# Optimization experiments

Hardware: AMD Instinct MI355X
Metric: run time of the kernel (lower is better)

## Reference

```python
"""One inference step of a hybrid diffusion / flow-matching backbone (4 interleaved layers).

Layer pattern: layer l uses token mixer (l mod 2): even layers = bidirectional gated linear
attention (GLA, chunked, low-rank data-dependent decay), odd layers = grouped-query softmax
attention with QK-norm and 2-D axial rotary positions on latent tokens. Each layer is a single
adaLN-modulated pre-RMSNorm sub-layer whose branch carries a SiLU gate path (Mamba-block style).
Context tokens are an un-noised prefix of the same trunk: modulated by c_ctx, they read only context.
Latent tokens read context through cached context keys/values (attention layers) and by starting
each directional scan from that direction's final context state (GLA layers).

Inputs:
  x_prompt  (BATCH, SEQ, D_MODEL)            context tokens of new requests (group i)
  x_sample  (DEC_BATCH, DEC_SEQ, D_MODEL)    noisy latent tokens, grid of width GRID_W (group ii)
  state_gla (DEC_BATCH, N_GLA, 2, GLA_HEADS, GLA_DK, GLA_DV)   final context scan states [fwd, bwd]
  cache_k   (DEC_BATCH, N_ATT, PAST_LEN, ATT_KV_HEADS, HEAD_DIM) context keys (QK-normed, no rotary)
  cache_v   (DEC_BATCH, N_ATT, PAST_LEN, ATT_KV_HEADS, HEAD_DIM) context values
  c         (DEC_BATCH, D_MODEL)             conditioning vector of each denoising request
  c_ctx     (D_MODEL,)                       learned constant conditioning of context tokens
  + weights.
Output tuple (y_prompt, y_sample, state_gla_new, cache_k_new, cache_v_new):
  y_prompt      (BATCH, SEQ, D_MODEL)
  y_sample      (DEC_BATCH, DEC_SEQ, D_MODEL)
  state_gla_new (BATCH, N_GLA, 2, GLA_HEADS, GLA_DK, GLA_DV)
  cache_k_new   (BATCH, N_ATT, SEQ, ATT_KV_HEADS, HEAD_DIM)
  cache_v_new   (BATCH, N_ATT, SEQ, ATT_KV_HEADS, HEAD_DIM)
"""
import jax, jax.numpy as jnp
from jax import lax

D_MODEL = 1024
BATCH = 16
SEQ = 256
DEPTH = 4
DEC_BATCH = 4
DEC_SEQ = 1024
PAST_LEN = 256

GRID_W = 64
N_MIXERS = 2
N_GLA = (DEPTH + 1) // 2
N_ATT = DEPTH // 2
GLA_HEADS = 4
GLA_DK = D_MODEL // 2 // GLA_HEADS
GLA_DV = D_MODEL // GLA_HEADS
GLA_RANK = 16
GLA_TAU = 16.0
GLA_CHUNK = 64
GLA_QD = GLA_HEADS * GLA_DK
GLA_VD = GLA_HEADS * GLA_DV
GLA_IN = 2 * GLA_QD + 2 * GLA_VD
HEAD_DIM = 128
ATT_HEADS = D_MODEL // HEAD_DIM
ATT_KV_HEADS = ATT_HEADS // 4
ATT_QD = ATT_HEADS * HEAD_DIM
ATT_KD = ATT_KV_HEADS * HEAD_DIM
ATT_IN = 2 * ATT_QD + 2 * ATT_KD
Q_BLOCK = 128
ROPE_THETA = 10000.0
EPS = 1e-6


def rms_norm(x, g):
    xf = x.astype(jnp.float32)
    y = xf * lax.rsqrt(jnp.mean(xf * xf, axis=-1, keepdims=True) + EPS)
    return (y * g.astype(jnp.float32)).astype(x.dtype)


def rope_2d(x):
    T = x.shape[1]
    rows = T // GRID_W
    row = jnp.repeat(jnp.arange(rows), GRID_W)
    col = jnp.tile(jnp.arange(GRID_W), rows)
    half = HEAD_DIM // 2
    nf = half // 2
    freqs = ROPE_THETA ** (-jnp.arange(nf, dtype=jnp.float32) / nf)

    def rot(seg, pos):
        ang = pos.astype(jnp.float32)[:, None] * freqs[None, :]
        cos = jnp.cos(ang)[None, :, None, :]
        sin = jnp.sin(ang)[None, :, None, :]
        a, b = seg[..., :nf], seg[..., nf:]
        return jnp.concatenate([a * cos - b * sin, b * cos + a * sin], axis=-1)

    xf = x.astype(jnp.float32)
    out = jnp.concatenate([rot(xf[..., :half], row), rot(xf[..., half:], col)], axis=-1)
    return out.astype(x.dtype)


def to_chunks(a):
    B, T, H, d = a.shape
    return a.reshape(B, T // GLA_CHUNK, GLA_CHUNK, H, d).transpose(1, 0, 3, 2, 4)


def gla_chunked(q, k, v, logg, s0):
    B, T, H, _ = q.shape
    qc, kc, vc, gc = (to_chunks(a.astype(jnp.float32)) for a in (q, k, v, logg))
    mask = jnp.tril(jnp.ones((GLA_CHUNK, GLA_CHUNK), dtype=bool))

    def step(S, inp):
        qi, ki, vi, gi = inp
        b = jnp.cumsum(gi, axis=2)
        b_last = b[:, :, -1:, :]
        qe = qi * jnp.exp(b)
        ke = ki * jnp.exp(-b)
        a = jnp.where(mask, jnp.einsum("bhtk,bhsk->bhts", qe, ke), 0.0)
        o = jnp.einsum("bhts,bhsv->bhtv", a, vi) + jnp.einsum("bhtk,bhkv->bhtv", qe, S)
        S = jnp.exp(b_last[:, :, 0, :])[..., None] * S + jnp.einsum(
            "bhsk,bhsv->bhkv", ki * jnp.exp(b_last - b), vi)
        return S, o

    S, o = lax.scan(step, s0.astype(jnp.float32), (qc, kc, vc, gc))
    o = o.transpose(1, 0, 3, 2, 4).reshape(B, T, H, -1)
    return o, S


def gla_mixer(h, w_in, wa1, wa2, ba, onorm, w_out, s0):
    B, T, _ = h.shape
    proj = h @ w_in
    q, k, v, gate = jnp.split(proj, [GLA_QD, 2 * GLA_QD, 2 * GLA_QD + GLA_VD], axis=-1)
    q = q.reshape(B, T, GLA_HEADS, GLA_DK) * (GLA_DK ** -0.5)
    k = k.reshape(B, T, GLA_HEADS, GLA_DK)
    v = v.reshape(B, T, GLA_HEADS, GLA_DV)

    def decay(d):
        z = ((h @ wa1[d]) @ wa2[d] + ba[d]).astype(jnp.float32)
        return (jax.nn.log_sigmoid(z) / GLA_TAU).reshape(B, T, GLA_HEADS, GLA_DK)

    flip = lambda a: a[:, ::-1]
    o_f, s_f = gla_chunked(q, k, v, decay(0), s0[:, 0])
    o_b, s_b = gla_chunked(flip(q), flip(k), flip(v), flip(decay(1)), s0[:, 1])
    o = rms_norm(o_f + flip(o_b), onorm).reshape(B, T, GLA_VD).astype(h.dtype)
    y = (o * jax.nn.silu(gate)) @ w_out
    return y, jnp.stack([s_f, s_b], axis=1).astype(h.dtype)


def attn_project(h, w_in, qn, kn):
    B, T, _ = h.shape
    proj = h @ w_in
    q, k, v, gate = jnp.split(proj, [ATT_QD, ATT_QD + ATT_KD, ATT_QD + 2 * ATT_KD], axis=-1)
    q = rms_norm(q.reshape(B, T, ATT_HEADS, HEAD_DIM), qn)
    k = rms_norm(k.reshape(B, T, ATT_KV_HEADS, HEAD_DIM), kn)
    v = v.reshape(B, T, ATT_KV_HEADS, HEAD_DIM)
    return q, k, v, gate


def attend_blocks(q, keys, vals):
    B, T = q.shape[0], q.shape[1]
    G = ATT_HEADS // ATT_KV_HEADS
    nb = T // Q_BLOCK
    qb = q.reshape(B, nb, Q_BLOCK, ATT_KV_HEADS, G, HEAD_DIM).transpose(1, 0, 2, 3, 4, 5)
    scale = HEAD_DIM ** -0.5

    def one(qblk):
        s = jnp.einsum("bqhgd,bkhd->bhgqk", qblk, keys).astype(jnp.float32) * scale
        p = jax.nn.softmax(s, axis=-1).astype(vals.dtype)
        return jnp.einsum("bhgqk,bkhd->bqhgd", p, vals)

    o = lax.map(one, qb)
    return o.transpose(1, 0, 2, 3, 4, 5).reshape(B, T, ATT_QD)


def split_mod(mod):
    return jnp.split(mod, 3, axis=-1)


def setup_inputs(seed: int = 0) -> dict:
    key = jax.random.key(seed)
    ks = jax.random.split(key, 24)
    f32 = jnp.float32
    nrm = lambda k, shape, s: jax.random.normal(k, shape, f32) * s
    return {
        "x_prompt": nrm(ks[0], (BATCH, SEQ, D_MODEL), 1.0),
        "x_sample": nrm(ks[1], (DEC_BATCH, DEC_SEQ, D_MODEL), 1.0),
        "state_gla": nrm(ks[2], (DEC_BATCH, N_GLA, 2, GLA_HEADS, GLA_DK, GLA_DV), 1.0),
        "cache_k": nrm(ks[3], (DEC_BATCH, N_ATT, PAST_LEN, ATT_KV_HEADS, HEAD_DIM), 1.0),
        "cache_v": nrm(ks[4], (DEC_BATCH, N_ATT, PAST_LEN, ATT_KV_HEADS, HEAD_DIM), 1.0),
        "c": nrm(ks[5], (DEC_BATCH, D_MODEL), 1.0),
        "c_ctx": nrm(ks[6], (D_MODEL,), 1.0),
        "norm_g": 1.0 + nrm(ks[7], (DEPTH, D_MODEL), 0.1),
        "w_ada": nrm(ks[8], (DEPTH, D_MODEL, 3 * D_MODEL), 0.5 * D_MODEL ** -0.5),
        "b_ada": nrm(ks[9], (DEPTH, 3 * D_MODEL), 0.02),
        "gla_w_in": nrm(ks[10], (N_GLA, D_MODEL, GLA_IN), D_MODEL ** -0.5),
        "gla_wa1": nrm(ks[11], (N_GLA, 2, D_MODEL, GLA_RANK), D_MODEL ** -0.5),
        "gla_wa2": nrm(ks[12], (N_GLA, 2, GLA_RANK, GLA_QD), GLA_RANK ** -0.5),
        "gla_ba": nrm(ks[13], (N_GLA, 2, GLA_QD), 0.1),
        "gla_onorm": 1.0 + nrm(ks[14], (N_GLA, GLA_DV), 0.1),
        "gla_w_out": nrm(ks[15], (N_GLA, GLA_VD, D_MODEL), GLA_VD ** -0.5),
        "att_w_in": nrm(ks[16], (N_ATT, D_MODEL, ATT_IN), D_MODEL ** -0.5),
        "att_qnorm": 1.0 + nrm(ks[17], (N_ATT, HEAD_DIM), 0.1),
        "att_knorm": 1.0 + nrm(ks[18], (N_ATT, HEAD_DIM), 0.1),
        "att_w_out": nrm(ks[19], (N_ATT, ATT_QD, D_MODEL), ATT_QD ** -0.5),
    }


def reference(x_prompt, x_sample, state_gla, cache_k, cache_v, c, c_ctx, norm_g, w_ada, b_ada,
              gla_w_in, gla_wa1, gla_wa2, gla_ba, gla_onorm, gla_w_out,
              att_w_in, att_qnorm, att_knorm, att_w_out):
    xp, xs = x_prompt, x_sample
    Bp = xp.shape[0]
    gla_states, ctx_keys, ctx_vals = [], [], []
    for l in range(DEPTH):
        i = l // N_MIXERS
        mod_p = (jax.nn.silu(c_ctx) @ w_ada[l] + b_ada[l])[None, None, :]
        mod_s = (jax.nn.silu(c) @ w_ada[l] + b_ada[l])[:, None, :]
        sh_p, sc_p, gt_p = split_mod(mod_p)
        sh_s, sc_s, gt_s = split_mod(mod_s)
        hp = rms_norm(xp, norm_g[l]) * (1.0 + sc_p) + sh_p
        hs = rms_norm(xs, norm_g[l]) * (1.0 + sc_s) + sh_s
        if l % N_MIXERS == 0:
            s_zero = jnp.zeros((Bp, 2, GLA_HEADS, GLA_DK, GLA_DV), xp.dtype)
            out_p, st = gla_mixer(hp, gla_w_in[i], gla_wa1[i], gla_wa2[i], gla_ba[i],
                                  gla_onorm[i], gla_w_out[i], s_zero)
            out_s, _ = gla_mixer(hs, gla_w_in[i], gla_wa1[i], gla_wa2[i], gla_ba[i],
                                 gla_onorm[i], gla_w_out[i], state_gla[:, i])
            gla_states.append(st)
        else:
            qp, kp, vp, gp = attn_project(hp, att_w_in[i], att_qnorm[i], att_knorm[i])
            out_p = (attend_blocks(qp, kp, vp) * jax.nn.silu(gp)) @ att_w_out[i]
            ctx_keys.append(kp)
            ctx_vals.append(vp)
            qs, ks_, vs, gs = attn_project(hs, att_w_in[i], att_qnorm[i], att_knorm[i])
            qs = rope_2d(qs)
            ks_ = rope_2d(ks_)
            keys = jnp.concatenate([ks_, cache_k[:, i].astype(ks_.dtype)], axis=1)
            vals = jnp.concatenate([vs, cache_v[:, i].astype(vs.dtype)], axis=1)
            out_s = (attend_blocks(qs, keys, vals) * jax.nn.silu(gs)) @ att_w_out[i]
        xp = xp + gt_p * out_p
        xs = xs + gt_s * out_s
    state_gla_new = jnp.stack(gla_states, axis=1)
    cache_k_new = jnp.stack(ctx_keys, axis=1)
    cache_v_new = jnp.stack(ctx_vals, axis=1)
    return (xp, xs, state_gla_new, cache_k_new, cache_v_new)
```

## Files before the change

### kernel.hip

```cpp
#include <hip/hip_runtime.h>
#include <hip/hip_cooperative_groups.h>
#include <stdint.h>
#include <stdio.h>
namespace cg = cooperative_groups;

typedef unsigned short bfr;
using bf16x8 = __attribute__((ext_vector_type(8))) short;
using bf16x4 = __attribute__((ext_vector_type(4))) short;
using f32x16 = __attribute__((ext_vector_type(16))) float;
using f32x4 = __attribute__((ext_vector_type(4))) float;
#define DI __device__ __forceinline__
#define MFMA32(a, b, c) __builtin_amdgcn_mfma_f32_32x32x16_bf16((a), (b), (c), 0, 0, 0)

constexpr int NTOK = 8192;
constexpr int DM = 1024;
constexpr int NPT = 4096;
constexpr float EPSN = 1e-6f;
constexpr int GLA_NPAD = 3200;
constexpr int ATT_N = 2560;

constexpr size_t OFF_WT_GLA_IN = 0;
constexpr size_t OFF_WT_GLA_OUT = OFF_WT_GLA_IN + 2ull * GLA_NPAD * 1024 * 2;
constexpr size_t OFF_WT_ATT_IN = OFF_WT_GLA_OUT + 2ull * 1024 * 1024 * 2;
constexpr size_t OFF_WT_ATT_OUT = OFF_WT_ATT_IN + 2ull * ATT_N * 1024 * 2;
constexpr size_t OFF_MOD = OFF_WT_ATT_OUT + 2ull * 1024 * 1024 * 2;
constexpr size_t OFF_ROPE = OFF_MOD + 4ull * 5 * 3072 * 4;
constexpr size_t OFF_H = OFF_ROPE + 2ull * 64 * 32 * 4;
constexpr size_t OFF_PROJ = OFF_H + (size_t)NTOK * 1024 * 2;
constexpr size_t OFF_TBUF = OFF_PROJ + (size_t)NTOK * 3072 * 2;
constexpr size_t OFF_QE = OFF_TBUF + (size_t)NTOK * 32 * 4;
constexpr size_t OFF_KDT = OFF_QE + 2ull * NTOK * 512 * 2;
constexpr size_t OFF_ABUF = OFF_KDT + 2ull * NTOK * 512 * 2;
constexpr size_t OFF_ELAST = OFF_ABUF + 1024ull * 64 * 64 * 2;
constexpr size_t OFF_O = OFF_ELAST + 1024ull * 128 * 4;
constexpr size_t OFF_U = OFF_O + 2ull * NTOK * 1024 * 2;
constexpr size_t OFF_KS = OFF_U + (size_t)NTOK * 1024 * 2;
constexpr size_t OFF_VST = OFF_KS + 2ull * 4 * 1280 * 256 * 2;
constexpr size_t OFF_BAR = OFF_VST + 2ull * 4 * 1280 * 256 * 2;
constexpr size_t WS_END = OFF_BAR + 3456 * 4;
constexpr size_t PJ_GQ = 0;
constexpr size_t PJ_GK = (size_t)NTOK * 512 * 2;
constexpr size_t PJ_GG = (size_t)NTOK * 1024 * 2;
constexpr size_t PJ_GVT = (size_t)NTOK * 2048 * 2;
constexpr size_t PJ_AQ = 0;
constexpr size_t PJ_AG = (size_t)NTOK * 1024 * 2;
constexpr size_t PJ_AKP = (size_t)NTOK * 2048 * 2;
constexpr size_t PJ_AVPT = PJ_AKP + 4096ull * 256 * 2;

constexpr size_t OUT_STATE = 2ull * 4096 * 1024;
constexpr size_t OUT_CK = OUT_STATE + 16ull * 2 * 2 * 4 * 128 * 256;
constexpr size_t OUT_CV = OUT_CK + 16ull * 2 * 256 * 2 * 128;

constexpr int SMEM_BYTES = 73728;

struct Params {
  const float* in[20];
  float* out;
  unsigned char* ws;
  int never;
  int pad;
};
enum { I_XP = 0, I_XS, I_STATE, I_CK, I_CV, I_C, I_CCTX, I_NORMG, I_WADA, I_BADA, I_GWIN, I_GWA1, I_GWA2, I_GBA,
       I_GONORM, I_GWOUT, I_AWIN, I_AQN, I_AKN, I_AWOUT };

DI bfr f2bf(float x) {
  unsigned u = __float_as_uint(x);
  u += 0x7fffu + ((u >> 16) & 1u);
  return (bfr)(u >> 16);
}
DI float bf2f(bfr b) { return __uint_as_float(((unsigned)b) << 16); }
DI unsigned pack2(float a, float b) { return (unsigned)f2bf(a) | ((unsigned)f2bf(b) << 16); }
DI int crow(int reg, int h) { return (reg & 3) + 8 * (reg >> 2) + 4 * h; }
DI float siluf(float x) { return x / (1.f + __expf(-x)); }
DI int modrow(int row) { return row < NPT ? 0 : 1 + ((row - NPT) >> 10); }
DI const float* xrow_ptr(const Params& p, int l, int row) {
  if (l == 0) return row < NPT ? p.in[I_XP] + (size_t)row * DM : p.in[I_XS] + (size_t)(row - NPT) * DM;
  return p.out + (size_t)row * DM;
}
DI float wave_sum(float v) {
#pragma unroll
  for (int o = 32; o >= 1; o >>= 1) v += __shfl_xor(v, o);
  return v;
}
DI float half_sum(float v) {
#pragma unroll
  for (int o = 16; o >= 1; o >>= 1) v += __shfl_xor(v, o);
  return v;
}

DI void transpose_tile(const float* __restrict__ src, int src_ld, int k0, int n0, int ncols, bfr* __restrict__ dst,
                       size_t dst_ld, unsigned char* smem) {
  float* tile = (float*)smem;
  const int tid = threadIdx.x;
  const int c4 = (tid & 15) * 4, kr = tid >> 4;
#pragma unroll
  for (int j = 0; j < 4; ++j) {
    int k = kr + 16 * j;
    if (c4 < ncols) {
      float4 v = *(const float4*)(src + (size_t)(k0 + k) * src_ld + n0 + c4);
      tile[k * 65 + c4] = v.x; tile[k * 65 + c4 + 1] = v.y; tile[k * 65 + c4 + 2] = v.z; tile[k * 65 + c4 + 3] = v.w;
    }
  }
  __syncthreads();
  const int n = tid >> 2, kq = (tid & 3) * 16;
  if (n < ncols) {
    unsigned pk[8];
#pragma unroll
    for (int j = 0; j < 8; ++j) pk[j] = pack2(tile[(kq + 2 * j) * 65 + n], tile[(kq + 2 * j + 1) * 65 + n]);
    uint4* d = (uint4*)(dst + (size_t)(n0 + n) * dst_ld + k0 + kq);
    d[0] = make_uint4(pk[0], pk[1], pk[2], pk[3]);
    d[1] = make_uint4(pk[4], pk[5], pk[6], pk[7]);
  }
  __syncthreads();
}

DI void mod_unit(const Params& p, int unit, unsigned char* smem) {
  const int l = unit / 96, n0 = (unit % 96) * 32;
  float* sil = (float*)smem;
  float* red = sil + 5 * 1024;
  const int tid = threadIdx.x;
  for (int e = tid; e < 5 * 1024; e += 256) {
    int r = e >> 10, k = e & 1023;
    float cv = r == 0 ? p.in[I_CCTX][k] : p.in[I_C][(r - 1) * 1024 + k];
    sil[e] = cv / (1.f + expf(-cv));
  }
  __syncthreads();
  const int kg = tid >> 5, cn = tid & 31;
  const float* w = p.in[I_WADA] + (size_t)l * 1024 * 3072 + n0 + cn;
  float a0 = 0, a1 = 0, a2 = 0, a3 = 0, a4 = 0;
#pragma unroll 8
  for (int kk = 0; kk < 128; ++kk) {
    int k = kg * 128 + kk;
    float wv = w[(size_t)k * 3072];
    a0 += sil[k] * wv; a1 += sil[1024 + k] * wv; a2 += sil[2048 + k] * wv; a3 += sil[3072 + k] * wv; a4 += sil[4096 + k] * wv;
  }
  red[(kg * 5 + 0) * 32 + cn] = a0; red[(kg * 5 + 1) * 32 + cn] = a1; red[(kg * 5 + 2) * 32 + cn] = a2;
  red[(kg * 5 + 3) * 32 + cn] = a3; red[(kg * 5 + 4) * 32 + cn] = a4;
  __syncthreads();
  if (tid < 160) {
    int r = tid >> 5;
    float s = p.in[I_BADA][l * 3072 + n0 + cn];
#pragma unroll
    for (int g = 0; g < 8; ++g) s += red[(g * 5 + r) * 32 + cn];
    ((float*)(p.ws + OFF_MOD))[(l * 5 + r) * 3072 + n0 + cn] = s;
  }
  __syncthreads();
}

DI void phase0(const Params& p, unsigned char* smem) {
  constexpr int U_MOD = 384;
  constexpr int U_GIN = 2 * 16 * 48;
  constexpr int U_GA1 = 2 * 2 * 16;
  constexpr int U_GZ = 2;
  constexpr int U_GOUT = 2 * 16 * 16;
  constexpr int U_AIN = 2 * 16 * 40;
  constexpr int U_AOUT = 2 * 16 * 16;
// ... 123 lines not shown
                  f32x16 (&acc)[2][2]) {
  bfr* sA = (bfr*)smem;
  bfr* sB = sA + 2 * 128 * 72;
  const int tid = threadIdx.x, lane = tid & 63, w = tid >> 6, wm = w >> 1, wn = w & 1, r = lane & 31, hh = lane >> 5;
  const int lrow = tid >> 3, lch = (tid & 7) * 8;
  const bfr* gA = A + (size_t)(m0 + lrow) * K + lch;
  const bfr* gB = Bt + (size_t)(n0 + lrow) * K + lch;
#pragma unroll
  for (int a = 0; a < 2; ++a)
#pragma unroll
    for (int b = 0; b < 2; ++b)
#pragma unroll
      for (int i = 0; i < 16; ++i) acc[a][b][i] = 0.f;
  uint4 ra[4], rb[4];
#pragma unroll
  for (int j = 0; j < 4; ++j) {
    ra[j] = *(const uint4*)(gA + (size_t)(32 * j) * K);
    rb[j] = *(const uint4*)(gB + (size_t)(32 * j) * K);
  }
#pragma unroll
  for (int j = 0; j < 4; ++j) {
    *(uint4*)(sA + (lrow + 32 * j) * 72 + lch) = ra[j];
    *(uint4*)(sB + (lrow + 32 * j) * 72 + lch) = rb[j];
  }
  __syncthreads();
  const int KT = K >> 6;
  for (int kt = 0; kt < KT; ++kt) {
    const int cur = kt & 1;
    if (kt + 1 < KT) {
#pragma unroll
      for (int j = 0; j < 4; ++j) {
        ra[j] = *(const uint4*)(gA + (size_t)(32 * j) * K + (kt + 1) * 64);
        rb[j] = *(const uint4*)(gB + (size_t)(32 * j) * K + (kt + 1) * 64);
      }
    }
    const bfr* cA = sA + cur * 128 * 72;
    const bfr* cB = sB + cur * 128 * 72;
#pragma unroll
    for (int kk = 0; kk < 4; ++kk) {
      bf16x8 a[2], b[2];
#pragma unroll
      for (int mb = 0; mb < 2; ++mb) a[mb] = *(const bf16x8*)(cA + (64 * wm + 32 * mb + r) * 72 + 16 * kk + 8 * hh);
#pragma unroll
      for (int nb = 0; nb < 2; ++nb) b[nb] = *(const bf16x8*)(cB + (64 * wn + 32 * nb + r) * 72 + 16 * kk + 8 * hh);
#pragma unroll
      for (int mb = 0; mb < 2; ++mb)
#pragma unroll
        for (int nb = 0; nb < 2; ++nb) acc[mb][nb] = MFMA32(a[mb], b[nb], acc[mb][nb]);
    }
    if (kt + 1 < KT) {
      bfr* nA = sA + (cur ^ 1) * 128 * 72;
      bfr* nB = sB + (cur ^ 1) * 128 * 72;
#pragma unroll
      for (int j = 0; j < 4; ++j) {
        *(uint4*)(nA + (lrow + 32 * j) * 72 + lch) = ra[j];
        *(uint4*)(nB + (lrow + 32 * j) * 72 + lch) = rb[j];
      }
    }
    __syncthreads();
  }
}
DI void stage_acc(const f32x16 (&acc)[2][2], float* sC) {
  const int lane = threadIdx.x & 63, w = threadIdx.x >> 6, wm = w >> 1, wn = w & 1, r = lane & 31, hh = lane >> 5;
#pragma unroll
  for (int mb = 0; mb < 2; ++mb)
#pragma unroll
    for (int nb = 0; nb < 2; ++nb)
#pragma unroll
      for (int i = 0; i < 16; ++i) sC[(64 * wm + 32 * mb + crow(i, hh)) * 132 + 64 * wn + 32 * nb + r] = acc[mb][nb][i];
}
DI void stage_acc_t(const f32x16 (&acc)[2][2], float* sC) {
  const int lane = threadIdx.x & 63, w = threadIdx.x >> 6, wm = w >> 1, wn = w & 1, r = lane & 31, hh = lane >> 5;
#pragma unroll
  for (int mb = 0; mb < 2; ++mb)
#pragma unroll
    for (int nb = 0; nb < 2; ++nb)
#pragma unroll
      for (int g = 0; g < 4; ++g) {
        float4 v = make_float4(acc[mb][nb][4 * g], acc[mb][nb][4 * g + 1], acc[mb][nb][4 * g + 2], acc[mb][nb][4 * g + 3]);
        *(float4*)(sC + (64 * wn + 32 * nb + r) * 132 + 64 * wm + 32 * mb + 8 * g + 4 * hh) = v;
      }
}

DI void phase_gla_in(const Params& p, int gi, unsigned char* smem) {
  const bfr* A = (const bfr*)(p.ws + OFF_H);
  const bfr* Bt = (const bfr*)(p.ws + OFF_WT_GLA_IN) + (size_t)gi * GLA_NPAD * 1024;
  bfr* gq = (bfr*)(p.ws + OFF_PROJ + PJ_GQ);
  bfr* gk = (bfr*)(p.ws + OFF_PROJ + PJ_GK);
  bfr* gg = (bfr*)(p.ws + OFF_PROJ + PJ_GG);
  bfr* gvt = (bfr*)(p.ws + OFF_PROJ + PJ_GVT);
  float* tb = (float*)(p.ws + OFF_TBUF);
  float* sC = (float*)smem;
  const int tid = threadIdx.x;
  constexpr int NT = 25, MT = 64;
  for (int tile = blockIdx.x; tile < NT * MT; tile += gridDim.x) {
    const int mt = tile / NT, nt = tile % NT, m0 = mt * 128, n0 = nt * 128;
    f32x16 acc[2][2];
    gemm_core(A, Bt, 1024, m0, n0, smem, acc);
    if (nt >= 8 && nt < 16) {
      stage_acc_t(acc, sC);
      __syncthreads();
#pragma unroll 4
      for (int it = 0; it < 16; ++it) {
        int idx = it * 256 + tid, col = idx >> 5, r4 = (idx & 31) * 4;
        float4 v = *(const float4*)(sC + col * 132 + r4);
        *(uint2*)(gvt + (size_t)((nt - 8) * 128 + col) * NTOK + m0 + r4) = make_uint2(pack2(v.x, v.y), pack2(v.z, v.w));
      }
    } else {
      stage_acc(acc, sC);
      __syncthreads();
#pragma unroll 4
      for (int it = 0; it < 16; ++it) {
        int idx = it * 256 + tid, row = idx >> 5, c4 = (idx & 31) * 4;
        float4 v = *(const float4*)(sC + row * 132 + c4);
        size_t grow = m0 + row;
        if (nt < 4) {
          const float s = 0.08838834764831845f;
          *(uint2*)(gq + grow * 512 + n0 + c4) = make_uint2(pack2(v.x * s, v.y * s), pack2(v.z * s, v.w * s));
        } else if (nt < 8) {
          *(uint2*)(gk + grow * 512 + (n0 - 512) + c4) = make_uint2(pack2(v.x, v.y), pack2(v.z, v.w));
        } else if (nt < 24) {
          *(uint2*)(gg + grow * 1024 + (n0 - 2048) + c4) =
              make_uint2(pack2(siluf(v.x), siluf(v.y)), pack2(siluf(v.z), siluf(v.w)));
        } else {
          if (c4 < 32) *(float4*)(tb + grow * 32 + c4) = v;
        }
      }
    }
    __syncthreads();
  }
}

DI void phase_gla_prep(const Params& p, int gi, unsigned char* smem) {
  const bfr* gq = (const bfr*)(p.ws + OFF_PROJ + PJ_GQ);
  const bfr* gk = (const bfr*)(p.ws + OFF_PROJ + PJ_GK);
  const float* tb = (const float*)(p.ws + OFF_TBUF);
  bfr* qe_o = (bfr*)(p.ws + OFF_QE);
  bfr* kdt_o = (bfr*)(p.ws + OFF_KDT);
  bfr* a_o = (bfr*)(p.ws + OFF_ABUF);
  float* el_o = (float*)(p.ws + OFF_ELAST);
  bfr* sQ = (bfr*)smem;
  bfr* sK = sQ + 64 * 136;
  float* tl = (float*)(sK + 64 * 136);
  float* tot = tl + 64 * 16;
  const int tid = threadIdx.x, lane = tid & 63, w = tid >> 6, r = lane & 31, hh = lane >> 5;
  const int dk = tid & 127, half = tid >> 7;
  for (int u = blockIdx.x; u < 1024; u += gridDim.x) {
    const int d = u >> 9, cgi = (u >> 2) & 127, hd = u & 3;
    const int token0 = cgi * 64;
    {
      int s = tid >> 2, j4 = (tid & 3) * 4;
      *(float4*)(tl + s * 16 + j4) = *(const float4*)(tb + (size_t)(token0 + s) * 32 + d * 16 + j4);
    }
#pragma unroll
    for (int j = 0; j < 4; ++j) {
      int id = j * 256 + tid, row = id >> 4, ch = (id & 15) * 8;
      *(uint4*)(sQ + row * 136 + ch) = *(const uint4*)(gq + (size_t)(token0 + row) * 512 + hd * 128 + ch);
      *(uint4*)(sK + row * 136 + ch) = *(const uint4*)(gk + (size_t)(token0 + row) * 512 + hd * 128 + ch);
    }
    float w2[16];
    const float* wa2 = p.in[I_GWA2] + (size_t)(gi * 2 + d) * 16 * 512 + hd * 128 + dk;
#pragma unroll
    for (int j = 0; j < 16; ++j) w2[j] = wa2[j * 512];
    const float bias = p.in[I_GBA][(gi * 2 + d) * 512 + hd * 128 + dk];
    __syncthreads();
    float pc[32];
    float cum = 0.f;
#pragma unroll
    for (int sl = 0; sl < 32; ++sl) {
      const float* tr = tl + (half * 32 + sl) * 16;
      float z = bias;
#pragma unroll
      for (int j4 = 0; j4 < 4; ++j4) {
        float4 tv = *(const float4*)(tr + j4 * 4);
        z += tv.x * w2[j4 * 4] + tv.y * w2[j4 * 4 + 1] + tv.z * w2[j4 * 4 + 2] + tv.w * w2[j4 * 4 + 3];
      }
      float lg = (fminf(z, 0.f) - log1pf(expf(-fabsf(z)))) * (1.f / 16.f);
      cum += lg;
      pc[sl] = cum;
    }
    tot[half * 128 + dk] = cum;
    __syncthreads();
    const float t0 = tot[dk], t1 = tot[128 + dk];
    const float total = t0 + t1;
    const float base = half ? t0 : 0.f;
    const float etot = expf(total);
    if (half == 0) el_o[(size_t)u * 128 + dk] = etot;
    unsigned kdp[16];
    float kd_prev = 0.f;
#pragma unroll
    for (int sl = 0; sl < 32; ++sl) {
      const int s = half * 32 + sl;
      const float pin = base + pc[sl];
      const float pex = base + (sl == 0 ? 0.f : pc[sl == 0 ? 0 : sl - 1]);
      const float b = d ? (total - pex) : pin;
      const float qv = bf2f(sQ[s * 136 + dk]), kv = bf2f(sK[s * 136 + dk]);
      const float eb = expf(b), enb = 1.f / eb;
      const float qe = qv * eb, ke = kv * enb, kd = kv * (etot * enb);
      sQ[s * 136 + dk] = f2bf(qe);
      sK[s * 136 + dk] = f2bf(ke);
      if (sl & 1) kdp[sl >> 1] = pack2(kd_prev, kd); else kd_prev = kd;
    }
    {
      uint4* dst = (uint4*)(kdt_o + ((size_t)u * 128 + dk) * 64 + half * 32);
      dst[0] = make_uint4(kdp[0], kdp[1], kdp[2], kdp[3]);
      dst[1] = make_uint4(kdp[4], kdp[5], kdp[6], kdp[7]);
      dst[2] = make_uint4(kdp[8], kdp[9], kdp[10], kdp[11]);
      dst[3] = make_uint4(kdp[12], kdp[13], kdp[14], kdp[15]);
    }
    __syncthreads();
#pragma unroll
    for (int j = 0; j < 4; ++j) {
      int id = j * 256 + tid, row = id >> 4, ch = (id & 15) * 8;
      *(uint4*)(qe_o + ((size_t)u * 64 + row) * 128 + ch) = *(const uint4*)(sQ + row * 136 + ch);
    }
    const int sb = w >> 1, tbk = w & 1;
    f32x16 acc;
#pragma unroll
    for (int i = 0; i < 16; ++i) acc[i] = 0.f;
#pragma unroll
    for (int kk = 0; kk < 8; ++kk) {
      bf16x8 a = *(const bf16x8*)(sK + (32 * sb + r) * 136 + 16 * kk + 8 * hh);
      bf16x8 b = *(const bf16x8*)(sQ + (32 * tbk + r) * 136 + 16 * kk + 8 * hh);
      acc = MFMA32(a, b, acc);
    }
    const int t = 32 * tbk + r;
#pragma unroll
    for (int g = 0; g < 4; ++g) {
      const int s4 = 32 * sb + 8 * g + 4 * hh;
      float v[4];
#pragma unroll
      for (int j = 0; j < 4; ++j) {
        const int s = s4 + j;
        const bool keep = d ? (s >= t) : (s <= t);
        v[j] = keep ? acc[4 * g + j] : 0.f;
      }
      *(uint2*)(a_o + ((size_t)u * 64 + t) * 64 + s4) = make_uint2(pack2(v[0], v[1]), pack2(v[2], v[3]));
    }
    __syncthreads();
  }
}

DI void gla_scan_unit(const Params& p, int gi, bool sample, int b, int rem, unsigned char* smem) {
  const int hd = rem >> 3, d = (rem >> 2) & 1, sp = rem & 3;
  const int nch = sample ? 16 : 4;
  const int cg0 = sample ? 64 + b * 16 : b * 4;
  const bfr* qe_i = (const bfr*)(p.ws + OFF_QE);
  const bfr* kdt_i = (const bfr*)(p.ws + OFF_KDT);
  const bfr* a_i = (const bfr*)(p.ws + OFF_ABUF);
  const float* el_i = (const float*)(p.ws + OFF_ELAST);
  const bfr* gvt = (const bfr*)(p.ws + OFF_PROJ + PJ_GVT);
  bfr* o_o = (bfr*)(p.ws + OFF_O) + (size_t)d * NTOK * 1024;
  bfr* sSt = (bfr*)smem;
  bfr* sQ = sSt + 64 * 136;
  bfr* sA = sQ + 64 * 136;
  bfr* sV = sA + 64 * 72;
  bfr* sKd = sV + 64 * 72;
  const int tid = threadIdx.x, lane = tid & 63, w = tid >> 6, r = lane & 31, hh = lane >> 5;
  f32x16 S[2];
  if (sample) {
    const float* st = p.in[I_STATE] + ((((size_t)(b * 2 + gi) * 2 + d) * 4 + hd) * 128) * 256 + sp * 64;
#pragma unroll
    for (int nb = 0; nb < 2; ++nb)
#pragma unroll
      for (int i = 0; i < 16; ++i) S[nb][i] = st[(size_t)(32 * w + crow(i, hh)) * 256 + 32 * nb + r];
  } else {
#pragma unroll
    for (int nb = 0; nb < 2; ++nb)
#pragma unroll
      for (int i = 0; i < 16; ++i) S[nb][i] = 0.f;
  }
  for (int c = 0; c < nch; ++c) {
    const int cl = d ? nch - 1 - c : c;
    const int cgi = cg0 + cl;
    const int u = (d * 128 + cgi) * 4 + hd;
    const int token0 = cgi * 64;
#pragma unroll
    for (int j = 0; j < 4; ++j) {
      int id = j * 256 + tid, row = id >> 4, ch = (id & 15) * 8;
      *(uint4*)(sQ + row * 136 + ch) = *(const uint4*)(qe_i + ((size_t)u * 64 + row) * 128 + ch);
// ... 26 lines not shown
      for (int i = 0; i < 16; ++i) oa[i] = 0.f;
#pragma unroll
      for (int kk = 0; kk < 8; ++kk) {
        bf16x8 a = *(const bf16x8*)(sQ + (32 * tbk + r) * 136 + 16 * kk + 8 * hh);
        bf16x8 bb = *(const bf16x8*)(sSt + (32 * nbo + r) * 136 + 16 * kk + 8 * hh);
        oa = MFMA32(a, bb, oa);
      }
#pragma unroll
      for (int kk = 0; kk < 4; ++kk) {
        bf16x8 a = *(const bf16x8*)(sA + (32 * tbk + r) * 72 + 16 * kk + 8 * hh);
        bf16x8 bb = *(const bf16x8*)(sV + (32 * nbo + r) * 72 + 16 * kk + 8 * hh);
        oa = MFMA32(a, bb, oa);
      }
#pragma unroll
      for (int i = 0; i < 16; ++i)
        o_o[(size_t)(token0 + 32 * tbk + crow(i, hh)) * 1024 + hd * 256 + sp * 64 + 32 * nbo + r] = f2bf(oa[i]);
    }
#pragma unroll
    for (int nb = 0; nb < 2; ++nb)
#pragma unroll
      for (int g = 0; g < 4; ++g) {
        S[nb][4 * g] *= el[g].x; S[nb][4 * g + 1] *= el[g].y; S[nb][4 * g + 2] *= el[g].z; S[nb][4 * g + 3] *= el[g].w;
      }
#pragma unroll
    for (int kk = 0; kk < 4; ++kk) {
      bf16x8 a = *(const bf16x8*)(sKd + (32 * w + r) * 72 + 16 * kk + 8 * hh);
#pragma unroll
      for (int nb = 0; nb < 2; ++nb) {
        bf16x8 bb = *(const bf16x8*)(sV + (32 * nb + r) * 72 + 16 * kk + 8 * hh);
        S[nb] = MFMA32(a, bb, S[nb]);
      }
    }
    __syncthreads();
  }
  if (!sample) {
    float* so = p.out + OUT_STATE + ((((size_t)(b * 2 + gi) * 2 + d) * 4 + hd) * 128) * 256 + sp * 64;
#pragma unroll
    for (int nb = 0; nb < 2; ++nb)
#pragma unroll
      for (int i = 0; i < 16; ++i) so[(size_t)(32 * w + crow(i, hh)) * 256 + 32 * nb + r] = S[nb][i];
  }
}
DI void phase_gla_scan(const Params& p, int gi, unsigned char* smem) {
  const int nb = gridDim.x, bid = blockIdx.x;
  int idx, step;
  if (nb >= 256) { idx = bid; step = bid < 128 ? 640 : nb - 128; }
  else { idx = bid; step = nb; }
  for (; idx < 640; idx += step) {
    const bool sample = idx < 128;
    const int q = sample ? idx : idx - 128;
    gla_scan_unit(p, gi, sample, q >> 5, q & 31, smem);
  }
}

DI void phase_gla_post(const Params& p, int gi) {
  const int lane = threadIdx.x & 63;
  const int gw = blockIdx.x * 4 + (threadIdx.x >> 6), nw = gridDim.x * 4;
  const bfr* o0 = (const bfr*)(p.ws + OFF_O);
  const bfr* o1 = o0 + (size_t)NTOK * 1024;
  const bfr* gg = (const bfr*)(p.ws + OFF_PROJ + PJ_GG);
  bfr* uo = (bfr*)(p.ws + OFF_U);
  const float4 on = *(const float4*)(p.in[I_GONORM] + gi * 256 + lane * 4);
  for (int row = gw; row < NTOK; row += nw) {
#pragma unroll
    for (int hd = 0; hd < 4; ++hd) {
      size_t idx = (size_t)row * 1024 + hd * 256 + lane * 4;
      uint2 a = *(const uint2*)(o0 + idx), b = *(const uint2*)(o1 + idx), g = *(const uint2*)(gg + idx);
      float v0 = bf2f(a.x & 0xffff) + bf2f(b.x & 0xffff), v1 = bf2f(a.x >> 16) + bf2f(b.x >> 16);
      float v2 = bf2f(a.y & 0xffff) + bf2f(b.y & 0xffff), v3 = bf2f(a.y >> 16) + bf2f(b.y >> 16);
      float ss = wave_sum(v0 * v0 + v1 * v1 + v2 * v2 + v3 * v3);
      float rstd = rsqrtf(ss * (1.f / 256.f) + EPSN);
      float r0 = v0 * rstd * on.x * bf2f(g.x & 0xffff), r1 = v1 * rstd * on.y * bf2f(g.x >> 16);
      float r2 = v2 * rstd * on.z * bf2f(g.y & 0xffff), r3 = v3 * rstd * on.w * bf2f(g.y >> 16);
      *(uint2*)(uo + idx) = make_uint2(pack2(r0, r1), pack2(r2, r3));
    }
  }
}

DI void phase_out_proj(const Params& p, int l, const bfr* Bt, unsigned char* smem) {
  const bfr* A = (const bfr*)(p.ws + OFF_U);
  const float* mod = (const float*)(p.ws + OFF_MOD) + (size_t)l * 5 * 3072;
  float* sC = (float*)smem;
  const int tid = threadIdx.x;
  for (int tile = blockIdx.x; tile < 8 * 64; tile += gridDim.x) {
    const int mt = tile >> 3, nt = tile & 7, m0 = mt * 128, n0 = nt * 128;
    f32x16 acc[2][2];
    gemm_core(A, Bt, 1024, m0, n0, smem, acc);
    stage_acc(acc, sC);
    __syncthreads();
#pragma unroll 4
    for (int it = 0; it < 16; ++it) {
      int idx = it * 256 + tid, row = idx >> 5, c4 = (idx & 31) * 4;
      float4 v = *(const float4*)(sC + row * 132 + c4);
      int grow = m0 + row, col = n0 + c4;
      float4 xo = *(const float4*)(xrow_ptr(p, l, grow) + col);
      float4 gt = *(const float4*)(mod + modrow(grow) * 3072 + 2048 + col);
      float4 o = make_float4(xo.x + gt.x * v.x, xo.y + gt.y * v.y, xo.z + gt.z * v.z, xo.w + gt.w * v.w);
      *(float4*)(p.out + (size_t)grow * DM + col) = o;
    }
    __syncthreads();
  }
}

DI void phase_att_in(const Params& p, int ai, unsigned char* smem) {
  const bfr* A = (const bfr*)(p.ws + OFF_H);
  const bfr* Bt = (const bfr*)(p.ws + OFF_WT_ATT_IN) + (size_t)ai * ATT_N * 1024;
  bfr* aq = (bfr*)(p.ws + OFF_PROJ + PJ_AQ);
  bfr* ag = (bfr*)(p.ws + OFF_PROJ + PJ_AG);
  bfr* akp = (bfr*)(p.ws + OFF_PROJ + PJ_AKP);
  bfr* avpt = (bfr*)(p.ws + OFF_PROJ + PJ_AVPT);
  bfr* ks = (bfr*)(p.ws + OFF_KS);
  bfr* vst = (bfr*)(p.ws + OFF_VST);
  const float* rc = (const float*)(p.ws + OFF_ROPE);
  const float* rs = rc + 64 * 32;
  const float* qn = p.in[I_AQN] + ai * 128;
  const float* kn = p.in[I_AKN] + ai * 128;
  float* sC = (float*)smem;
  const int tid = threadIdx.x;
  constexpr int NT = 20, MT = 64;
  for (int tile = blockIdx.x; tile < NT * MT; tile += gridDim.x) {
    const int mt = tile / NT, nt = tile % NT, m0 = mt * 128, n0 = nt * 128;
    const bool samp = m0 >= NPT;
    f32x16 acc[2][2];
    gemm_core(A, Bt, 1024, m0, n0, smem, acc);
    if (nt == 10 || nt == 11) {
      const int hk = nt - 10;
      stage_acc_t(acc, sC);
      __syncthreads();
      bfr* dst; size_t ldt;
      if (!samp) { int b = m0 >> 8, t0 = m0 & 255; dst = avpt + (size_t)((b * 2 + hk) * 128) * 256 + t0; ldt = 256; }
      else { int b = (m0 - NPT) >> 10, t0 = (m0 - NPT) & 1023; dst = vst + (size_t)(((ai * 4 + b) * 2 + hk) * 128) * 1280 + t0; ldt = 1280; }
#pragma unroll 4
      for (int it = 0; it < 16; ++it) {
        int idx = it * 256 + tid, col = idx >> 5, r4 = (idx & 31) * 4;
        float4 v = *(const float4*)(sC + col * 132 + r4);
        *(uint2*)(dst + (size_t)col * ldt + r4) = make_uint2(pack2(v.x, v.y), pack2(v.z, v.w));
      }
      if (!samp) {
        __syncthreads();
        stage_acc(acc, sC);
        __syncthreads();
        const int b = m0 >> 8, t0 = m0 & 255;
#pragma unroll 4
        for (int it = 0; it < 16; ++it) {
          int idx = it * 256 + tid, row = idx >> 5, c4 = (idx & 31) * 4;
          float4 v = *(const float4*)(sC + row * 132 + c4);
          *(float4*)(p.out + OUT_CV + ((((size_t)b * 2 + ai) * 256 + t0 + row) * 2 + hk) * 128 + c4) = v;
        }
      }
    } else {
      stage_acc(acc, sC);
      __syncthreads();
#pragma unroll 2
      for (int it = 0; it < 16; ++it) {
        int idx = it * 256 + tid, row = idx >> 5, c4 = (idx & 31) * 4;
        float4 v = *(const float4*)(sC + row * 132 + c4);
        const int grow = m0 + row;
        if (nt >= 12) {
          *(uint2*)(ag + (size_t)grow * 1024 + (n0 - 1536) + c4) =
              make_uint2(pack2(siluf(v.x), siluf(v.y)), pack2(siluf(v.z), siluf(v.w)));
        } else {
          float ss = half_sum(v.x * v.x + v.y * v.y + v.z * v.z + v.w * v.w);
          const float rstd = rsqrtf(ss * (1.f / 128.f) + EPSN);
          const float* wn = nt < 8 ? qn : kn;
          float4 wv = *(const float4*)(wn + c4);
          float4 xn = make_float4(v.x * rstd * wv.x, v.y * rstd * wv.y, v.z * rstd * wv.z, v.w * rstd * wv.w);
          float4 o = xn;
          if (samp) {
            const int cp = c4 ^ 32;
            float4 pv = *(const float4*)(sC + row * 132 + cp);
            float4 pw = *(const float4*)(wn + cp);
            float4 pn = make_float4(pv.x * rstd * pw.x, pv.y * rstd * pw.y, pv.z * rstd * pw.z, pv.w * rstd * pw.w);
            const int t = (grow - NPT) & 1023;
            const int pos = (c4 < 64) ? (t >> 6) : (t & 63);
            float4 cs = *(const float4*)(rc + pos * 32 + (c4 & 31));
            float4 sn = *(const float4*)(rs + pos * 32 + (c4 & 31));
            const float sg = (c4 & 32) ? 1.f : -1.f;
            o = make_float4(xn.x * cs.x + sg * pn.x * sn.x, xn.y * cs.y + sg * pn.y * sn.y,
                            xn.z * cs.z + sg * pn.z * sn.z, xn.w * cs.w + sg * pn.w * sn.w);
          }
          if (nt < 8) {
            const float s = 0.08838834764831845f * 1.4426950408889634f;
            *(uint2*)(aq + (size_t)grow * 1024 + n0 + c4) = make_uint2(pack2(o.x * s, o.y * s), pack2(o.z * s, o.w * s));
          } else {
            const int hk = nt - 8;
            uint2 ob = make_uint2(pack2(o.x, o.y), pack2(o.z, o.w));
            if (!samp) {
              const int b = grow >> 8, t = grow & 255;
              *(float4*)(p.out + OUT_CK + ((((size_t)b * 2 + ai) * 256 + t) * 2 + hk) * 128 + c4) = o;
              *(uint2*)(akp + (size_t)grow * 256 + hk * 128 + c4) = ob;
            } else {
              const int b = (grow - NPT) >> 10, t = (grow - NPT) & 1023;
              *(uint2*)(ks + ((size_t)(ai * 4 + b) * 1280 + t) * 256 + hk * 128 + c4) = ob;
            }
          }
        }
      }
    }
    __syncthreads();
  }
}

DI void attn_unit(const Params& p, int ai, bool sample, int unit, unsigned char* smem) {
  int b, hkv, qb, ntile, tokq0;
  const bfr* Kb; const bfr* Vb; size_t ldt;
  if (sample) {
    b = unit >> 6; hkv = (unit >> 5) & 1; qb = unit & 31; ntile = 20;
    tokq0 = NPT + b * 1024 + qb * 32;
    Kb = (const bfr*)(p.ws + OFF_KS) + (size_t)(ai * 4 + b) * 1280 * 256 + hkv * 128;
    Vb = (const bfr*)(p.ws + OFF_VST) + (size_t)(((ai * 4 + b) * 2 + hkv) * 128) * 1280; ldt = 1280;
  } else {
    b = unit >> 4; hkv = (unit >> 3) & 1; qb = unit & 7; ntile = 4;
    tokq0 = b * 256 + qb * 32;
    Kb = (const bfr*)(p.ws + OFF_PROJ + PJ_AKP) + (size_t)(b * 256) * 256 + hkv * 128;
    Vb = (const bfr*)(p.ws + OFF_PROJ + PJ_AVPT) + (size_t)((b * 2 + hkv) * 128) * 256; ldt = 256;
  }
  const bfr* aq = (const bfr*)(p.ws + OFF_PROJ + PJ_AQ);
  const bfr* ag = (const bfr*)(p.ws + OFF_PROJ + PJ_AG);
  bfr* uo = (bfr*)(p.ws + OFF_U);
  const int tid = threadIdx.x, lane = tid & 63, w = tid >> 6, r = lane & 31, hh = lane >> 5;
  const int hq = hkv * 4 + w;
  bfr* sK = (bfr*)smem;
  bfr* sV = sK + 2 * 64 * 136;
  bf16x8 qf[8];
#pragma unroll
  for (int kk = 0; kk < 8; ++kk) qf[kk] = *(const bf16x8*)(aq + (size_t)(tokq0 + r) * 1024 + hq * 128 + 16 * kk + 8 * hh);
  f32x16 oacc[4];
#pragma unroll
  for (int a = 0; a < 4; ++a)
#pragma unroll
    for (int i = 0; i < 16; ++i) oacc[a][i] = 0.f;
  float m_run = -INFINITY, l_run = 0.f;
  uint4 rk[4], rv[4];
  const int krow = tid >> 4, kch = (tid & 15) * 8;
  const int vrow = tid >> 3, vch = (tid & 7) * 8;
#pragma unroll
  for (int j = 0; j < 4; ++j) {
    rk[j] = *(const uint4*)(Kb + (size_t)(krow + 16 * j) * 256 + kch);
    rv[j] = *(const uint4*)(Vb + (size_t)(vrow + 32 * j) * ldt + vch);
  }
#pragma unroll
  for (int j = 0; j < 4; ++j) {
    *(uint4*)(sK + (krow + 16 * j) * 136 + kch) = rk[j];
    *(uint4*)(sV + (vrow + 32 * j) * 72 + vch) = rv[j];
  }
  __syncthreads();
  for (int kt = 0; kt < ntile; ++kt) {
    const int cur = kt & 1;
    {
      const int key0 = (kt + 1 < ntile ? kt + 1 : kt) * 64;
#pragma unroll
      for (int j = 0; j < 4; ++j) {
        rk[j] = *(const uint4*)(Kb + (size_t)(key0 + krow + 16 * j) * 256 + kch);
        rv[j] = *(const uint4*)(Vb + (size_t)(vrow + 32 * j) * ldt + key0 + vch);
      }
    }
    const bfr* cK = sK + cur * 64 * 136;
    const bfr* cV = sV + cur * 128 * 72;
    f32x16 sacc[2];
#pragma unroll
    for (int kb = 0; kb < 2; ++kb) {
#pragma unroll
      for (int i = 0; i < 16; ++i) sacc[kb][i] = 0.f;
#pragma unroll
      for (int kk = 0; kk < 8; ++kk) {
        bf16x8 a = *(const bf16x8*)(cK + (32 * kb + r) * 136 + 16 * kk + 8 * hh);
        sacc[kb] = MFMA32(a, qf[kk], sacc[kb]);
      }
    }
    float mt = sacc[0][0];
#pragma unroll
    for (int kb = 0; kb < 2; ++kb)
#pragma unroll
      for (int i = 0; i < 16; ++i) mt = fmaxf(mt, sacc[kb][i]);
    mt = fmaxf(mt, __shfl_xor(mt, 32));
    const float m_new = fmaxf(m_run, mt);
    const float alpha = exp2f(m_run - m_new);
    m_run = m_new;
    float ls = 0.f;
#pragma unroll
    for (int kb = 0; kb < 2; ++kb)
#pragma unroll
      for (int i = 0; i < 16; ++i) { float pv = exp2f(sacc[kb][i] - m_new); sacc[kb][i] = pv; ls += pv; }
    l_run = l_run * alpha + ls;
#pragma unroll
    for (int a = 0; a < 4; ++a)
#pragma unroll
      for (int i = 0; i < 16; ++i) oacc[a][i] *= alpha;
#pragma unroll
    for (int kb = 0; kb < 2; ++kb)
#pragma unroll
      for (int s2 = 0; s2 < 2; ++s2) {
        unsigned pk[4];
#pragma unroll
        for (int j = 0; j < 4; ++j) pk[j] = pack2(sacc[kb][8 * s2 + 2 * j], sacc[kb][8 * s2 + 2 * j + 1]);
        bf16x8 pb = __builtin_bit_cast(bf16x8, make_uint4(pk[0], pk[1], pk[2], pk[3]));
#pragma unroll
        for (int dvb = 0; dvb < 4; ++dvb) {
          const bfr* vp = cV + (32 * dvb + r) * 72 + 32 * kb + 16 * s2 + 4 * hh;
          uint2 lo = *(const uint2*)vp, hi = *(const uint2*)(vp + 8);
          bf16x8 av = __builtin_bit_cast(bf16x8, make_uint4(lo.x, lo.y, hi.x, hi.y));
          oacc[dvb] = MFMA32(av, pb, oacc[dvb]);
        }
      }
    {
      bfr* nK = sK + (cur ^ 1) * 64 * 136;
      bfr* nV = sV + (cur ^ 1) * 128 * 72;
#pragma unroll
      for (int j = 0; j < 4; ++j) {
        *(uint4*)(nK + (krow + 16 * j) * 136 + kch) = rk[j];
        *(uint4*)(nV + (vrow + 32 * j) * 72 + vch) = rv[j];
      }
    }
    __syncthreads();
  }
  const float lt = l_run + __shfl_xor(l_run, 32);
  const float inv = 1.f / lt;
#pragma unroll
  for (int dvb = 0; dvb < 4; ++dvb)
#pragma unroll
    for (int g = 0; g < 4; ++g) {
      size_t idx = (size_t)(tokq0 + r) * 1024 + hq * 128 + 32 * dvb + 8 * g + 4 * hh;
      uint2 gv = *(const uint2*)(ag + idx);
      float o0 = oacc[dvb][4 * g] * inv * bf2f(gv.x & 0xffff), o1 = oacc[dvb][4 * g + 1] * inv * bf2f(gv.x >> 16);
      float o2 = oacc[dvb][4 * g + 2] * inv * bf2f(gv.y & 0xffff), o3 = oacc[dvb][4 * g + 3] * inv * bf2f(gv.y >> 16);
      *(uint2*)(uo + idx) = make_uint2(pack2(o0, o1), pack2(o2, o3));
    }
}
DI void phase_attn(const Params& p, int ai, unsigned char* smem) {
  const int nb = gridDim.x, bid = blockIdx.x;
  int idx, step;
  if (nb >= 512) { idx = bid; step = bid < 256 ? 512 : nb - 256; }
  else { idx = bid; step = nb; }
  for (; idx < 512; idx += step) {
    const bool sample = idx < 256;
    attn_unit(p, ai, sample, sample ? idx : idx - 256, smem);
  }
}


#define XB_TMO      128
#define XB_XCNT(j)  (256  + 64 * (j))
#define XB_XSUB(j)  (1280 + 64 * (j))
#define XB_XGEN(j)  (2304 + 64 * (j))
#define XB_TOP      3328
#define XB_TOPGEN   3392
#define XCD_BAR_WORDS 3456
#define XB_SPIN_CAP (1u << 18)
#define LAS __attribute__((address_space(3)))
DI unsigned xb_ld(unsigned* p) { return __hip_atomic_load(p, __ATOMIC_RELAXED, __HIP_MEMORY_SCOPE_AGENT); }
DI unsigned xb_add(unsigned* p, unsigned v) { return __hip_atomic_fetch_add(p, v, __ATOMIC_RELAXED, __HIP_MEMORY_SCOPE_AGENT); }
DI unsigned xb_xcc_id() { return (unsigned)__builtin_amdgcn_s_getreg((3 << 11) | 20) & 0xFu; }
#define XB_SPIN(cond, bar) do { unsigned _sp = 0; while (cond) { __builtin_amdgcn_s_sleep(1); \
    if ((++_sp & 255u) == 0u) { if (xb_ld(&(bar)[XB_TMO])) break; if (_sp > XB_SPIN_CAP) { atomicAdd(&(bar)[XB_TMO], 1u); break; } } } } while (0)
struct XcdBarrier { unsigned* bar; unsigned x; volatile LAS unsigned* st; };
DI XcdBarrier xcd_barrier_post(unsigned* bar, volatile LAS unsigned* st) {
  XcdBarrier b; b.bar = bar; b.x = xb_xcc_id(); b.st = st;
  if (threadIdx.x == 0) (void)xb_add(&bar[XB_XCNT(b.x)], 1u);
  return b;
}
DI void xcd_barrier_complete(unsigned* bar, unsigned x, unsigned& nloc, unsigned& nx) {
  const unsigned G = gridDim.x * gridDim.y * gridDim.z;
  unsigned sum, cnt, mine, sp = 0u;
  for (;;) {
    sum = 0u; cnt = 0u; mine = 0u;
#pragma unroll
// ... 118 lines not shown
```

Before: 1.202 ms.

## Use hardware bf16 pack and fast math intrinsics; XCD-aware GEMM tile order

Replaces the software round-to-nearest bf16 conversion with the compiler's vector float-to-bf16 convert, and swaps expf, log1pf, division and exp2f for the fast hardware intrinsics in the SiLU, GLA decay and softmax paths. It also adds a tile iterator that, when the grid size is a multiple of 8, hands each group of blocks a fixed set of 8 M-tiles and walks N-tiles inside that set. The aim is cheaper elementwise conversions and better L2 reuse of A rows per XCD. Fast intrinsics lower accuracy a little, especially log1p for small arguments in the decay computation.

```diff
diff --git a/kernel.hip b/kernel.hip
--- a/kernel.hip
+++ b/kernel.hip
@@ -63,15 +63,16 @@
 enum { I_XP = 0, I_XS, I_STATE, I_CK, I_CV, I_C, I_CCTX, I_NORMG, I_WADA, I_BADA, I_GWIN, I_GWA1, I_GWA2, I_GBA,
        I_GONORM, I_GWOUT, I_AWIN, I_AQN, I_AKN, I_AWOUT };
 
-DI bfr f2bf(float x) {
-  unsigned u = __float_as_uint(x);
-  u += 0x7fffu + ((u >> 16) & 1u);
-  return (bfr)(u >> 16);
-}
+typedef __bf16 bf16v2 __attribute__((ext_vector_type(2)));
+typedef float f32v2 __attribute__((ext_vector_type(2)));
+DI unsigned pack2(float a, float b) {
+  f32v2 v = {a, b};
+  return __builtin_bit_cast(unsigned, __builtin_convertvector(v, bf16v2));
+}
+DI bfr f2bf(float x) { return (bfr)(pack2(x, x) & 0xffffu); }
 DI float bf2f(bfr b) { return __uint_as_float(((unsigned)b) << 16); }
-DI unsigned pack2(float a, float b) { return (unsigned)f2bf(a) | ((unsigned)f2bf(b) << 16); }
 DI int crow(int reg, int h) { return (reg & 3) + 8 * (reg >> 2) + 4 * h; }
-DI float siluf(float x) { return x / (1.f + __expf(-x)); }
+DI float siluf(float x) { return x * __builtin_amdgcn_rcpf(1.f + __expf(-x)); }
 DI int modrow(int row) { return row < NPT ? 0 : 1 + ((row - NPT) >> 10); }
 DI const float* xrow_ptr(const Params& p, int l, int row) {
   if (l == 0) return row < NPT ? p.in[I_XP] + (size_t)row * DM : p.in[I_XS] + (size_t)(row - NPT) * DM;
@@ -361,6 +362,19 @@
       }
 }
 
+struct TileIter {
+  int lt, step, nl, mbase, mmask, mshift;
+  DI TileIter(int NT) {
+    const int nblk = gridDim.x, bid = blockIdx.x;
+    if ((nblk & 7) == 0) { mbase = (bid & 7) * 8; lt = bid >> 3; step = nblk >> 3; nl = 8 * NT; mmask = 7; mshift = 3; }
+    else { mbase = 0; lt = bid; step = nblk; nl = 64 * NT; mmask = 63; mshift = 6; }
+  }
+  DI bool valid() const { return lt < nl; }
+  DI int mt() const { return mbase + (lt & mmask); }
+  DI int nt() const { return lt >> mshift; }
+  DI void next() { lt += step; }
+};
+
 DI void phase_gla_in(const Params& p, int gi, unsigned char* smem) {
   const bfr* A = (const bfr*)(p.ws + OFF_H);
   const bfr* Bt = (const bfr*)(p.ws + OFF_WT_GLA_IN) + (size_t)gi * GLA_NPAD * 1024;
@@ -372,8 +386,8 @@
   float* sC = (float*)smem;
   const int tid = threadIdx.x;
   constexpr int NT = 25, MT = 64;
-  for (int tile = blockIdx.x; tile < NT * MT; tile += gridDim.x) {
-    const int mt = tile / NT, nt = tile % NT, m0 = mt * 128, n0 = nt * 128;
+  for (TileIter ti(NT); ti.valid(); ti.next()) {
+    const int mt = ti.mt(), nt = ti.nt(), m0 = mt * 128, n0 = nt * 128;
     f32x16 acc[2][2];
     gemm_core(A, Bt, 1024, m0, n0, smem, acc);
     if (nt >= 8 && nt < 16) {
@@ -454,7 +468,7 @@
         float4 tv = *(const float4*)(tr + j4 * 4);
         z += tv.x * w2[j4 * 4] + tv.y * w2[j4 * 4 + 1] + tv.z * w2[j4 * 4 + 2] + tv.w * w2[j4 * 4 + 3];
       }
-      float lg = (fminf(z, 0.f) - log1pf(expf(-fabsf(z)))) * (1.f / 16.f);
+      float lg = (fminf(z, 0.f) - __logf(1.f + __expf(-fabsf(z)))) * (1.f / 16.f);
       cum += lg;
       pc[sl] = cum;
     }
@@ -463,7 +477,7 @@
     const float t0 = tot[dk], t1 = tot[128 + dk];
     const float total = t0 + t1;
     const float base = half ? t0 : 0.f;
-    const float etot = expf(total);
+    const float etot = __expf(total);
     if (half == 0) el_o[(size_t)u * 128 + dk] = etot;
     unsigned kdp[16];
     float kd_prev = 0.f;
@@ -474,7 +488,7 @@
       const float pex = base + (sl == 0 ? 0.f : pc[sl == 0 ? 0 : sl - 1]);
       const float b = d ? (total - pex) : pin;
       const float qv = bf2f(sQ[s * 136 + dk]), kv = bf2f(sK[s * 136 + dk]);
-      const float eb = expf(b), enb = 1.f / eb;
+      const float eb = __expf(b), enb = __builtin_amdgcn_rcpf(eb);
       const float qe = qv * eb, ke = kv * enb, kd = kv * (etot * enb);
       sQ[s * 136 + dk] = f2bf(qe);
       sK[s * 136 + dk] = f2bf(ke);
@@ -667,8 +681,8 @@
   const float* mod = (const float*)(p.ws + OFF_MOD) + (size_t)l * 5 * 3072;
   float* sC = (float*)smem;
   const int tid = threadIdx.x;
-  for (int tile = blockIdx.x; tile < 8 * 64; tile += gridDim.x) {
-    const int mt = tile >> 3, nt = tile & 7, m0 = mt * 128, n0 = nt * 128;
+  for (TileIter ti(8); ti.valid(); ti.next()) {
+    const int mt = ti.mt(), nt = ti.nt(), m0 = mt * 128, n0 = nt * 128;
     f32x16 acc[2][2];
     gemm_core(A, Bt, 1024, m0, n0, smem, acc);
     stage_acc(acc, sC);
@@ -703,8 +717,8 @@
   float* sC = (float*)smem;
   const int tid = threadIdx.x;
   constexpr int NT = 20, MT = 64;
-  for (int tile = blockIdx.x; tile < NT * MT; tile += gridDim.x) {
-    const int mt = tile / NT, nt = tile % NT, m0 = mt * 128, n0 = nt * 128;
+  for (TileIter ti(NT); ti.valid(); ti.next()) {
+    const int mt = ti.mt(), nt = ti.nt(), m0 = mt * 128, n0 = nt * 128;
     const bool samp = m0 >= NPT;
     f32x16 acc[2][2];
     gemm_core(A, Bt, 1024, m0, n0, smem, acc);
@@ -860,13 +874,13 @@
       for (int i = 0; i < 16; ++i) mt = fmaxf(mt, sacc[kb][i]);
     mt = fmaxf(mt, __shfl_xor(mt, 32));
     const float m_new = fmaxf(m_run, mt);
-    const float alpha = exp2f(m_run - m_new);
+    const float alpha = __builtin_amdgcn_exp2f(m_run - m_new);
     m_run = m_new;
     float ls = 0.f;
 #pragma unroll
     for (int kb = 0; kb < 2; ++kb)
 #pragma unroll
-      for (int i = 0; i < 16; ++i) { float pv = exp2f(sacc[kb][i] - m_new); sacc[kb][i] = pv; ls += pv; }
+      for (int i = 0; i < 16; ++i) { float pv = __builtin_amdgcn_exp2f(sacc[kb][i] - m_new); sacc[kb][i] = pv; ls += pv; }
     l_run = l_run * alpha + ls;
 #pragma unroll
     for (int a = 0; a < 4; ++a)
```

Result: faster. 1.132 ms (-5.8%).
